# Kernel optimization log

Measured on AMD Instinct MI355X. Metric: run time of the kernel, lower is better.

Reference implementation:

```python
import math
import jax, jax.numpy as jnp
from jax import lax

D_MODEL = 1024
BATCH = 16
SEQ = 256
DEPTH = 4
DEC_BATCH = 4
DEC_SEQ = 1024
PAST_LEN = 512

GRID_W = 64
N_MIXERS = 2
N_HYENA_LAYERS = (DEPTH + N_MIXERS - 1) // N_MIXERS
N_ATTN_LAYERS = DEPTH // N_MIXERS
HEAD_DIM = 128
N_HEADS = D_MODEL // HEAD_DIM
N_KV_HEADS = 2
GROUP = N_HEADS // N_KV_HEADS
QKV_DIM = (N_HEADS + 2 * N_KV_HEADS) * HEAD_DIM
Q_BLOCK = 128
ROPE_THETA = 10000.0
D_FF = ((8 * D_MODEL + 3 * 256 - 1) // (3 * 256)) * 256
N_BANDS = 16
FILTER_EMB = 1 + 2 * N_BANDS
FILTER_HIDDEN = 64
DECAY_TARGET = 1e-2
FAST_DECAY_PCT = 0.3
SLOW_DECAY_PCT = 1.5
MIN_DECAY = math.log(DECAY_TARGET) / SLOW_DECAY_PCT
MAX_DECAY = math.log(DECAY_TARGET) / FAST_DECAY_PCT
EPS = 1e-6


def rmsnorm(x, g):
    x32 = x.astype(jnp.float32)
    y = x32 * lax.rsqrt(jnp.mean(x32 * x32, axis=-1, keepdims=True) + EPS)
    return (y * g.astype(jnp.float32)).astype(x.dtype)


def adaln(cond, w, b):
    m = jax.nn.silu(cond) @ w + b
    return jnp.split(m[..., None, :], 6, axis=-1)


def modulate(x, g, shift, scale):
    return rmsnorm(x, g) * (1.0 + scale) + shift


def short_conv3(z, w, b):
    zp = jnp.pad(z, ((0, 0), (1, 1), (0, 0)))
    return zp[:, :-2] * w[0] + zp[:, 1:-1] * w[1] + zp[:, 2:] * w[2] + b


def hyena_filters(L, w1, b1, freq, w2, b2, w3):
    f32 = jnp.float32
    t = jnp.arange(L, dtype=f32) / L
    bands = jnp.arange(1, N_BANDS + 1, dtype=f32)
    ang = 2.0 * math.pi * t[:, None] * bands[None, :]
    feats = jnp.concatenate([t[:, None], jnp.cos(ang), jnp.sin(ang)], axis=-1)
    freq = freq.astype(f32)
    h = jnp.sin(freq[0] * (feats @ w1.astype(f32) + b1.astype(f32)))
    h = jnp.sin(freq[1] * (h @ w2.astype(f32) + b2.astype(f32)))
    h = h @ w3.astype(f32)
    deltas = jnp.abs(jnp.linspace(MIN_DECAY, MAX_DECAY, D_MODEL, dtype=f32))
    window = jnp.exp(-t[:, None] * deltas[None, :])
    h_f = h[:, :D_MODEL] * window
    h_b = h[:, D_MODEL:] * window * (jnp.arange(L) > 0).astype(f32)[:, None]
    norm = jnp.sqrt(jnp.sum(h_f * h_f + h_b * h_b, axis=0, keepdims=True) + EPS)
    return h_f / norm, h_b / norm


def bidir_long_conv(u, h_f, h_b, bias):
    L = u.shape[1]
    n = 2 * L
    u32 = u.astype(jnp.float32)
    Hf = jnp.fft.rfft(h_f, n=n, axis=0)
    Hb = jnp.fft.rfft(h_b, n=n, axis=0)
    y_f = jnp.fft.irfft(jnp.fft.rfft(u32, n=n, axis=1) * Hf, n=n, axis=1)[:, :L]
    y_b = jnp.flip(jnp.fft.irfft(jnp.fft.rfft(jnp.flip(u32, axis=1), n=n, axis=1) * Hb, n=n, axis=1)[:, :L], axis=1)
    return (y_f + y_b + u32 * bias.astype(jnp.float32)).astype(u.dtype)


def hyena_mixer(h, w_in, conv_w, conv_b, f_w1, f_b1, f_freq, f_w2, f_b2, f_w3, bias, w_out):
    L = h.shape[1]
    z = short_conv3(h @ w_in, conv_w, conv_b)
    x0, x1, v = jnp.split(z, 3, axis=-1)
    h_f, h_b = hyena_filters(L, f_w1, f_b1, f_freq, f_w2, f_b2, f_w3)
    y = x0 * bidir_long_conv(x1 * v, h_f, h_b, bias)
    return y @ w_out


def qkv_heads(h, w_qkv, q_g, k_g):
    B, T, _ = h.shape
    qkv = h @ w_qkv
    q = qkv[..., :N_HEADS * HEAD_DIM].reshape(B, T, N_HEADS, HEAD_DIM)
    k = qkv[..., N_HEADS * HEAD_DIM:(N_HEADS + N_KV_HEADS) * HEAD_DIM].reshape(B, T, N_KV_HEADS, HEAD_DIM)
    v = qkv[..., (N_HEADS + N_KV_HEADS) * HEAD_DIM:].reshape(B, T, N_KV_HEADS, HEAD_DIM)
    return rmsnorm(q, q_g), rmsnorm(k, k_g), v


def axial_rope_tables(T):
    ROWS = T // GRID_W
    row = jnp.repeat(jnp.arange(ROWS), GRID_W).astype(jnp.float32)
    col = jnp.tile(jnp.arange(GRID_W), ROWS).astype(jnp.float32)
    half = HEAD_DIM // 2
    freqs = ROPE_THETA ** (-jnp.arange(0, half, 2, dtype=jnp.float32) / half)
    ang = jnp.concatenate([row[:, None] * freqs[None, :], col[:, None] * freqs[None, :]], axis=-1)
    return jnp.cos(ang), jnp.sin(ang)


def apply_rope(x, cos, sin):
    B, T, H, Dh = x.shape
    xr = x.astype(jnp.float32).reshape(B, T, H, Dh // 2, 2)
    a, b = xr[..., 0], xr[..., 1]
    c = cos[None, :, None, :]
    s = sin[None, :, None, :]
    out = jnp.stack([a * c - b * s, a * s + b * c], axis=-1)
    return out.reshape(B, T, H, Dh).astype(x.dtype)


def block_attention(q, k, v):
    B, Tq, _, _ = q.shape
    nblk = Tq // Q_BLOCK
    scale = HEAD_DIM ** -0.5
    qb = q.reshape(B, nblk, Q_BLOCK, N_KV_HEADS, GROUP, HEAD_DIM).swapaxes(0, 1)
    k32 = k.astype(jnp.float32)

    def one_block(qblk):
        s = jnp.einsum('bqkgd,bskd->bkgqs', qblk.astype(jnp.float32), k32) * scale
        p = jax.nn.softmax(s, axis=-1)
        return jnp.einsum('bkgqs,bskd->bqkgd', p.astype(v.dtype), v)

    o = lax.map(one_block, qb)
    return o.swapaxes(0, 1).reshape(B, Tq, N_HEADS * HEAD_DIM)


def swiglu(h, wg, wu, wd):
    return (jax.nn.silu(h @ wg) * (h @ wu)) @ wd


def setup_inputs(seed: int = 0) -> dict:
    key = jax.random.key(seed)
    ks = jax.random.split(key, 32)
    f32 = jnp.float32

    def nrm(k, shape, s):
        return jax.random.normal(k, shape, f32) * s

    D = D_MODEL
    NH, NA = N_HYENA_LAYERS, N_ATTN_LAYERS
    return {
        "x_prompt": nrm(ks[0], (BATCH, SEQ, D), 1.0),
        "x_sample": nrm(ks[1], (DEC_BATCH, DEC_SEQ, D), 1.0),
        "cache_k": nrm(ks[2], (DEC_BATCH, NA, PAST_LEN, N_KV_HEADS, HEAD_DIM), 1.0),
        "cache_v": nrm(ks[3], (DEC_BATCH, NA, PAST_LEN, N_KV_HEADS, HEAD_DIM), 1.0),
        "c": nrm(ks[4], (DEC_BATCH, D), 1.0),
        "c_ctx": nrm(ks[5], (D,), 1.0),
        "mod_w": nrm(ks[6], (DEPTH, D, 6 * D), 0.5 * D ** -0.5),
        "mod_b": nrm(ks[7], (DEPTH, 6 * D), 0.02),
        "norm_mix": 1.0 + nrm(ks[8], (DEPTH, D), 0.02),
        "norm_ffn": 1.0 + nrm(ks[9], (DEPTH, D), 0.02),
        "hy_w_in": nrm(ks[10], (NH, D, 3 * D), D ** -0.5),
        "hy_conv_w": nrm(ks[11], (NH, 3, 3 * D), 3 ** -0.5),
        "hy_conv_b": nrm(ks[12], (NH, 3 * D), 0.02),
        "hy_f_w1": nrm(ks[13], (NH, FILTER_EMB, FILTER_HIDDEN), FILTER_EMB ** -0.5),
        "hy_f_b1": nrm(ks[14], (NH, FILTER_HIDDEN), 0.02),
        "hy_f_freq": 1.0 + nrm(ks[15], (NH, 2, FILTER_HIDDEN), 0.02),
        "hy_f_w2": nrm(ks[16], (NH, FILTER_HIDDEN, FILTER_HIDDEN), FILTER_HIDDEN ** -0.5),
        "hy_f_b2": nrm(ks[17], (NH, FILTER_HIDDEN), 0.02),
        "hy_f_w3": nrm(ks[18], (NH, FILTER_HIDDEN, 2 * D), FILTER_HIDDEN ** -0.5),
        "hy_bias": nrm(ks[19], (NH, D), 0.1),
        "hy_w_out": nrm(ks[20], (NH, D, D), D ** -0.5),
        "at_w_qkv": nrm(ks[21], (NA, D, QKV_DIM), D ** -0.5),
        "at_q_norm": 1.0 + nrm(ks[22], (NA, HEAD_DIM), 0.02),
        "at_k_norm": 1.0 + nrm(ks[23], (NA, HEAD_DIM), 0.02),
        "at_w_out": nrm(ks[24], (NA, N_HEADS * HEAD_DIM, D), (N_HEADS * HEAD_DIM) ** -0.5),
        "ffn_w_gate": nrm(ks[25], (DEPTH, D, D_FF), D ** -0.5),
        "ffn_w_up": nrm(ks[26], (DEPTH, D, D_FF), D ** -0.5),
        "ffn_w_down": nrm(ks[27], (DEPTH, D_FF, D), D_FF ** -0.5),
        "final_norm": 1.0 + nrm(ks[28], (D,), 0.02),
    }


def reference(x_prompt, x_sample, cache_k, cache_v, c, c_ctx,
              mod_w, mod_b, norm_mix, norm_ffn,
              hy_w_in, hy_conv_w, hy_conv_b, hy_f_w1, hy_f_b1, hy_f_freq, hy_f_w2, hy_f_b2, hy_f_w3,
              hy_bias, hy_w_out,
              at_w_qkv, at_q_norm, at_k_norm, at_w_out,
              ffn_w_gate, ffn_w_up, ffn_w_down, final_norm):
    y_p = x_prompt
    y_s = x_sample
    cos_s, sin_s = axial_rope_tables(y_s.shape[1])
    new_k_list, new_v_list = [], []

    for i in range(DEPTH):
        sh_p, sc_p, g_p, sh2_p, sc2_p, g2_p = adaln(c_ctx, mod_w[i], mod_b[i])
        sh_s, sc_s, g_s, sh2_s, sc2_s, g2_s = adaln(c, mod_w[i], mod_b[i])
        h_p = modulate(y_p, norm_mix[i], sh_p, sc_p)
        h_s = modulate(y_s, norm_mix[i], sh_s, sc_s)
        j = i // N_MIXERS
        if i % N_MIXERS == 0:
            hy = (hy_w_in[j], hy_conv_w[j], hy_conv_b[j], hy_f_w1[j], hy_f_b1[j], hy_f_freq[j],
                  hy_f_w2[j], hy_f_b2[j], hy_f_w3[j], hy_bias[j], hy_w_out[j])
            m_p = hyena_mixer(h_p, *hy)
            m_s = hyena_mixer(h_s, *hy)
        else:
            q_p, k_p, v_p = qkv_heads(h_p, at_w_qkv[j], at_q_norm[j], at_k_norm[j])
            new_k_list.append(k_p)
            new_v_list.append(v_p)
            m_p = block_attention(q_p, k_p, v_p) @ at_w_out[j]
            q_s, k_s, v_s = qkv_heads(h_s, at_w_qkv[j], at_q_norm[j], at_k_norm[j])
            q_s = apply_rope(q_s, cos_s, sin_s)
            k_s = apply_rope(k_s, cos_s, sin_s)
            k_all = jnp.concatenate([k_s, cache_k[:, j]], axis=1)
            v_all = jnp.concatenate([v_s, cache_v[:, j]], axis=1)
            m_s = block_attention(q_s, k_all, v_all) @ at_w_out[j]
        y_p = y_p + g_p * m_p
        y_s = y_s + g_s * m_s
        f_p = modulate(y_p, norm_ffn[i], sh2_p, sc2_p)
        f_s = modulate(y_s, norm_ffn[i], sh2_s, sc2_s)
        y_p = y_p + g2_p * swiglu(f_p, ffn_w_gate[i], ffn_w_up[i], ffn_w_down[i])
        y_s = y_s + g2_s * swiglu(f_s, ffn_w_gate[i], ffn_w_up[i], ffn_w_down[i])

    y_prompt = rmsnorm(y_p, final_norm)
    y_sample = rmsnorm(y_s, final_norm)
    new_k = jnp.stack(new_k_list, axis=1)
    new_v = jnp.stack(new_v_list, axis=1)
    return (y_prompt, y_sample, new_k, new_v)
```

## Files before the change

kernel.hip:

```cpp
#include <hip/hip_runtime.h>
#include <hip/hip_cooperative_groups.h>
#include <cstdio>
#include <cstdint>
namespace cg = cooperative_groups;

typedef unsigned short bf16_t;
typedef short bf16x8 __attribute__((ext_vector_type(8)));
typedef float f32x4 __attribute__((ext_vector_type(4)));
typedef unsigned u32x4 __attribute__((ext_vector_type(4)));
typedef float f32x16 __attribute__((ext_vector_type(16)));

constexpr int D = 1024, MTOK = 8192, NPR = 4096;
constexpr int DFF = 2816, QKVD = 1536;
constexpr float EPS = 1e-6f;
constexpr float MIN_DECAY = -3.0701134573253944f, MAX_DECAY = -15.350567286626972f;

constexpr size_t MiB = 1u << 20;
constexpr size_t WS_MOD = 1 * MiB, WS_MODP = 2 * MiB, WS_FSQP = 6 * MiB, WS_RNORM = 7 * MiB, WS_FILT = 8 * MiB;
constexpr size_t WS_WIN = 28 * MiB, WS_WHO = 40 * MiB, WS_WQKV = 44 * MiB, WS_WAO = 50 * MiB, WS_WGU = 54 * MiB, WS_WDN = 98 * MiB;
constexpr size_t WS_Y = 120 * MiB, WS_XN = 152 * MiB, WS_R = 168 * MiB;
constexpr size_t WS_ZT = WS_R, WS_YG = WS_R + 48 * MiB, WS_P1 = WS_R + 64 * MiB;
constexpr size_t WS_QKV = WS_R, WS_Q = WS_R + 24 * MiB, WS_KP = WS_R + 40 * MiB, WS_VP = WS_R + 42 * MiB, WS_O = WS_R + 44 * MiB;
constexpr size_t WS_H = WS_R;
constexpr size_t WS_KS = WS_R + 96 * MiB, WS_VS = WS_R + 102 * MiB, WS_FRG = WS_R + 108 * MiB, WS_END = WS_R + 130 * MiB;
constexpr size_t FRG_J = 11 * MiB / 2, FRG_L1 = (size_t)1024 * (4 * 256 + 40);
constexpr size_t FILT_J = 10 * MiB / 4;
constexpr size_t FILT_L1 = 1024 * 512;

constexpr int LDS_BYTES = 147456;

struct Params {
  const float* in[29];
  float* out;
  unsigned char* ws;
  int ph_lo, ph_hi;
};
enum { I_XP = 0, I_XS, I_CK, I_CV, I_C, I_CCTX, I_MODW, I_MODB, I_NMIX, I_NFFN, I_HWIN, I_HCW, I_HCB, I_FW1, I_FB1, I_FFREQ, I_FW2, I_FB2, I_FW3,
       I_HBIAS, I_HWOUT, I_WQKV, I_QN, I_KN, I_WAO, I_WG, I_WU, I_WD, I_FN };

__device__ __forceinline__ bf16_t f2bf(float f) { unsigned u = __float_as_uint(f); u += 0x7FFFu + ((u >> 16) & 1u); return (bf16_t)(u >> 16); }
__device__ __forceinline__ float bf2f(bf16_t b) { return __uint_as_float(((unsigned)b) << 16); }
__device__ __forceinline__ unsigned pack2(float lo, float hi) { return (unsigned)f2bf(lo) | ((unsigned)f2bf(hi) << 16); }
__device__ __forceinline__ float wave_sum(float v) {
#pragma unroll
  for (int o = 32; o >= 1; o >>= 1) v += __shfl_xor(v, o);
  return v;
}
__device__ __forceinline__ float wave_max(float v) {
#pragma unroll
  for (int o = 32; o >= 1; o >>= 1) v = fmaxf(v, __shfl_xor(v, o));
  return v;
}
__device__ __forceinline__ int tidx() { int t = threadIdx.x; asm volatile("" : "+v"(t)); return t; }
__device__ __forceinline__ int cond_of(int m) { return m < NPR ? 4 : ((m - NPR) >> 10); }
__device__ __forceinline__ float silu_f(float x) { return x / (1.f + expf(-x)); }
__device__ __forceinline__ float sin_rev(float r) { return __builtin_amdgcn_sinf(r - rintf(r)); }
__device__ __forceinline__ float cos_rev(float r) { return __builtin_amdgcn_cosf(r - rintf(r)); }
constexpr float INV_2PI = 0.15915494309189535f;

struct TileDesc { const float* src; bf16_t* dst; int K, N, k0, n0, mode; };
constexpr int NT_WIN = 2 * 16 * 24, NT_WHO = 2 * 16 * 8, NT_WQKV = 2 * 16 * 12, NT_WAO = 2 * 16 * 8, NT_G = 4 * 16 * 22, NT_DN = 4 * 44 * 8;
constexpr int NT_CVT = NT_WIN + NT_WHO + NT_WQKV + NT_WAO + 2 * NT_G + NT_DN;
__device__ __forceinline__ TileDesc cvt_decode(const Params& p, int t) {
  TileDesc d;
  if (t < NT_WIN) { const int l = t / (16 * 24), r = t % (16 * 24); d.src = p.in[I_HWIN] + (size_t)l * D * 3072; d.dst = (bf16_t*)(p.ws + WS_WIN) + (size_t)l * 3072 * D; d.K = D; d.N = 3072; d.k0 = (r / 24) * 64; d.n0 = (r % 24) * 128; d.mode = 0; return d; }
  t -= NT_WIN;
  if (t < NT_WHO) { const int l = t / 128, r = t % 128; d.src = p.in[I_HWOUT] + (size_t)l * D * D; d.dst = (bf16_t*)(p.ws + WS_WHO) + (size_t)l * D * D; d.K = D; d.N = D; d.k0 = (r / 8) * 64; d.n0 = (r % 8) * 128; d.mode = 0; return d; }
  t -= NT_WHO;
  if (t < NT_WQKV) { const int l = t / (16 * 12), r = t % (16 * 12); d.src = p.in[I_WQKV] + (size_t)l * D * QKVD; d.dst = (bf16_t*)(p.ws + WS_WQKV) + (size_t)l * QKVD * D; d.K = D; d.N = QKVD; d.k0 = (r / 12) * 64; d.n0 = (r % 12) * 128; d.mode = 0; return d; }
  t -= NT_WQKV;
  if (t < NT_WAO) { const int l = t / 128, r = t % 128; d.src = p.in[I_WAO] + (size_t)l * D * D; d.dst = (bf16_t*)(p.ws + WS_WAO) + (size_t)l * D * D; d.K = D; d.N = D; d.k0 = (r / 8) * 64; d.n0 = (r % 8) * 128; d.mode = 0; return d; }
  t -= NT_WAO;
  if (t < 2 * NT_G) { const int up = t >= NT_G ? 1 : 0; t -= up * NT_G; const int l = t / (16 * 22), r = t % (16 * 22);
    d.src = p.in[up ? I_WU : I_WG] + (size_t)l * D * DFF; d.dst = (bf16_t*)(p.ws + WS_WGU) + (size_t)l * 2 * DFF * D; d.K = D; d.N = DFF; d.k0 = (r / 22) * 64; d.n0 = (r % 22) * 128; d.mode = 1 + up; return d; }
  t -= 2 * NT_G;
  { const int l = t / (44 * 8), r = t % (44 * 8); d.src = p.in[I_WD] + (size_t)l * DFF * D; d.dst = (bf16_t*)(p.ws + WS_WDN) + (size_t)l * D * DFF; d.K = DFF; d.N = D; d.k0 = (r / 8) * 64; d.n0 = (r % 8) * 128; d.mode = 0; return d; }
}
__device__ __forceinline__ void cvt_load(const TileDesc& d, int tid, f32x4 (&v)[4]) {
  const int r = tid >> 5, c4 = (tid & 31) * 4;
#pragma unroll
  for (int h = 0; h < 4; ++h) v[h] = *(const f32x4*)(d.src + (size_t)(d.k0 + r + 16 * h) * d.N + d.n0 + c4);
}
__device__ void cvt_all(const Params& p, float* tile  ) {
  const int tid = tidx(), G = gridDim.x;
  int t = blockIdx.x;
  if (t >= NT_CVT) return;
  TileDesc cur = cvt_decode(p, t);
  f32x4 v[4];
  cvt_load(cur, tid, v);
  for (;;) {
    __syncthreads();
    {
      const int r = tid >> 5, c4 = (tid & 31) * 4;
#pragma unroll
      for (int h = 0; h < 4; ++h) { float* q = tile + (r + 16 * h) * 129 + c4; q[0] = v[h][0]; q[1] = v[h][1]; q[2] = v[h][2]; q[3] = v[h][3]; }
    }
    const int tn = t + G; const bool has = tn < NT_CVT;
    TileDesc nx = cur;
    if (has) { nx = cvt_decode(p, tn); cvt_load(nx, tid, v); }
    __syncthreads();
    {
      const int n = tid >> 2, kc = (tid & 3) * 16;
      u32x4 w0, w1;
      w0.x = pack2(tile[(kc + 0) * 129 + n], tile[(kc + 1) * 129 + n]); w0.y = pack2(tile[(kc + 2) * 129 + n], tile[(kc + 3) * 129 + n]);
      w0.z = pack2(tile[(kc + 4) * 129 + n], tile[(kc + 5) * 129 + n]); w0.w = pack2(tile[(kc + 6) * 129 + n], tile[(kc + 7) * 129 + n]);
      w1.x = pack2(tile[(kc + 8) * 129 + n], tile[(kc + 9) * 129 + n]); w1.y = pack2(tile[(kc + 10) * 129 + n], tile[(kc + 11) * 129 + n]);
      w1.z = pack2(tile[(kc + 12) * 129 + n], tile[(kc + 13) * 129 + n]); w1.w = pack2(tile[(kc + 14) * 129 + n], tile[(kc + 15) * 129 + n]);
      const int ng = cur.n0 + n;
      const int row = cur.mode == 0 ? ng : ((ng >> 7) * 256 + (ng & 127) + (cur.mode == 2 ? 128 : 0));
      bf16_t* o = cur.dst + (size_t)row * cur.K + cur.k0 + kc;
      *(u32x4*)o = w0; *(u32x4*)(o + 8) = w1;
    }
    if (!has) break;
    cur = nx; t = tn;
  }
  __syncthreads();
}

constexpr int NT_MOD = 4 * 3 * 16;
__device__ void task_mod(const Params& p, int t, float* sl  ) {
  const int tid = tidx();
  const int l = t / 48, rem = t % 48, cb = rem / 16, kc = rem % 16;
  __syncthreads();
  if (tid < 320) {
    const int j = tid >> 6, k = kc * 64 + (tid & 63);
    const float x = j < 4 ? p.in[I_C][j * D + k] : p.in[I_CCTX][k];
    sl[tid] = silu_f(x);
  }
  __syncthreads();
  const int n = cb * 2048 + tid * 4;
  const float* w = p.in[I_MODW] + ((size_t)l * D + kc * 64) * 6144 + n;
  f32x4 a0 = {0.f, 0.f, 0.f, 0.f}, a1 = a0, a2 = a0, a3 = a0, a4 = a0;
#pragma unroll 8
  for (int k = 0; k < 64; ++k) {
    const f32x4 wv = *(const f32x4*)(w + (size_t)k * 6144);
    a0 += wv * sl[k]; a1 += wv * sl[64 + k]; a2 += wv * sl[128 + k]; a3 += wv * sl[192 + k]; a4 += wv * sl[256 + k];
  }
  float* o = (float*)(p.ws + WS_ZT) + ((size_t)(kc * 4 + l) * 5) * 6144 + n;
  *(f32x4*)o = a0; *(f32x4*)(o + 6144) = a1; *(f32x4*)(o + 2 * 6144) = a2; *(f32x4*)(o + 3 * 6144) = a3; *(f32x4*)(o + 4 * 6144) = a4;
}

constexpr int NT_FILT = 320;
constexpr int FL_H1 = 0, FL_H2 = 4160, FL_W1 = 8320, FL_W2 = FL_W1 + 2112, FL_W3 = FL_W2 + 4096, FL_END = FL_W3 + 16384;
__device__ void task_filt(const Params& p, int t, float* fl) {
  const int tid = tidx(), lane = tid & 63, wid = __builtin_amdgcn_readfirstlane(tid >> 6);
  const int combo = t >> 3, nchunk = t & 7;
  const int j = combo / 20, r = combo % 20;
  const int lsel = r < 4 ? 0 : 1, tchunk = r < 4 ? r : r - 4, L = lsel ? 1024 : 256;
  const int tt = lane, tpos = tchunk * 64 + tt;
  const float tn = (float)tpos / (float)L;
  float* h1 = fl + FL_H1; float* h2 = fl + FL_H2; float* w1 = fl + FL_W1; float* w2 = fl + FL_W2; float* w3 = fl + FL_W3;
  const float* b1 = p.in[I_FB1] + j * 64; const float* fr = p.in[I_FFREQ] + j * 128; const float* b2 = p.in[I_FB2] + j * 64;
  __syncthreads();
  {
    const f32x4* g1 = (const f32x4*)(p.in[I_FW1] + (size_t)j * 33 * 64); const f32x4* g2 = (const f32x4*)(p.in[I_FW2] + (size_t)j * 64 * 64);
    const float* g3 = p.in[I_FW3] + (size_t)j * 64 * 2048 + nchunk * 256;
    for (int i = tid; i < 528; i += 512) ((f32x4*)w1)[i] = g1[i];
    for (int i = tid; i < 1024; i += 512) ((f32x4*)w2)[i] = g2[i];
#pragma unroll
    for (int h = 0; h < 8; ++h) { const int i = tid + 512 * h, v = i >> 6, c4 = (i & 63) * 4; *(f32x4*)(w3 + v * 256 + c4) = *(const f32x4*)(g3 + (size_t)v * 2048 + c4); }
  }
  __syncthreads();
  const int u0 = wid * 8;
  {
    float acc[8];
#pragma unroll
    for (int uu = 0; uu < 8; ++uu) acc[uu] = tn * w1[u0 + uu];
// ... 49 lines not shown
#pragma unroll
  for (int q = 0; q < 32; ++q) h1[(wid * 32 + q) * 65 + lane] = acc[q];
  __syncthreads();
  if (tid < 256) { float s = 0.f; for (int k = 0; k < 64; ++k) s += h1[tid * 65 + ((k + tid) & 63)]; fsq[nchunk * 256 + tid] = s; }
}

__device__ void phase_p0(const Params& p, unsigned char* lds) {
  float* fl = (float*)lds;
  const int G = gridDim.x, b = blockIdx.x, tid = tidx();
  for (int t = b; t < NT_FILT + NT_MOD; t += G) {
    __syncthreads();
    if (t < NT_FILT) task_filt(p, t, fl);
    else task_mod(p, t - NT_FILT, fl);
  }
  cvt_all(p, fl);
  {
    f32x4* Y = (f32x4*)(p.ws + WS_Y);
    const f32x4* xp = (const f32x4*)p.in[I_XP]; const f32x4* xs = (const f32x4*)p.in[I_XS];
    const int half = NPR * D / 4;
    for (int i = b * 512 + tid; i < 2 * half; i += G * 512) Y[i] = i < half ? xp[i] : xs[i - half];
  }
  {
    bf16_t* KS = (bf16_t*)(p.ws + WS_KS); bf16_t* VS = (bf16_t*)(p.ws + WS_VS);
    const int n = 4 * 2 * 512 * 256;
    for (int i = b * 512 + tid; i < n; i += G * 512) {
      const int e = i & 255, pos = (i >> 8) & 511, j = (i >> 17) & 1, bb = i >> 18;
      const size_t o = ((size_t)(j * 4 + bb) * 1536 + 1024 + pos) * 256 + e;
      KS[o] = f2bf(p.in[I_CK][i]); VS[o] = f2bf(p.in[I_CV][i]);
    }
  }
}

__device__ void phase_p0b(const Params& p) {
  const int G = gridDim.x, b = blockIdx.x, tid = tidx();
  float* MOD = (float*)(p.ws + WS_MOD); const float* MP = (const float*)(p.ws + WS_ZT);
  for (int i = b * 512 + tid; i < 4 * 5 * 6144; i += G * 512) {
    const int n = i % 6144, l = i / (5 * 6144);
    float s = p.in[I_MODB][l * 6144 + n];
#pragma unroll
    for (int kc = 0; kc < 16; ++kc) s += MP[(size_t)kc * (4 * 5 * 6144) + i];
    MOD[i] = s;
  }
  float* RN = (float*)(p.ws + WS_RNORM); const float* FS = (const float*)(p.ws + WS_FSQP);
  for (int i = b * 512 + tid; i < 4096; i += G * 512) {
    const int c = i & 1023, jl = i >> 10, nch = (jl & 1) ? 16 : 4;
    float s = 0.f;
    for (int ch = 0; ch < nch; ++ch) s += FS[((size_t)jl * 16 + ch) * 2048 + c] + FS[((size_t)jl * 16 + ch) * 2048 + 1024 + c];
    RN[i] = 1.f / sqrtf(s + EPS);
  }
}

__device__ void phase_nm(const Params& p, int layer, int which, bool addp) {
  const int lane = tidx() & 63, wid = tidx() >> 6;
  float* Y = (float*)(p.ws + WS_Y); const float* P1 = (const float*)(p.ws + WS_P1); bf16_t* XN = (bf16_t*)(p.ws + WS_XN);
  const float* g = p.in[which ? I_NFFN : I_NMIX] + layer * D;
  for (int m = blockIdx.x * 8 + wid; m < MTOK; m += gridDim.x * 8) {
    float* y = Y + (size_t)m * D;
    f32x4 v[4]; float ss = 0.f;
#pragma unroll
    for (int i = 0; i < 4; ++i) { v[i] = *(const f32x4*)(y + i * 256 + lane * 4);
      if (addp) { v[i] += *(const f32x4*)(P1 + (size_t)m * D + i * 256 + lane * 4); *(f32x4*)(y + i * 256 + lane * 4) = v[i]; }
      ss += v[i][0] * v[i][0] + v[i][1] * v[i][1] + v[i][2] * v[i][2] + v[i][3] * v[i][3]; }
    ss = wave_sum(ss);
    const float r = rsqrtf(ss * (1.f / D) + EPS);
    const float* mod = (const float*)(p.ws + WS_MOD) + (size_t)(layer * 5 + cond_of(m)) * 6144 + which * 3072;
#pragma unroll
    for (int i = 0; i < 4; ++i) {
      const int k = i * 256 + lane * 4;
      const f32x4 gg = *(const f32x4*)(g + k), sh = *(const f32x4*)(mod + k), sc = *(const f32x4*)(mod + 1024 + k);
      float o[4];
#pragma unroll
      for (int e = 0; e < 4; ++e) o[e] = (v[i][e] * r * gg[e]) * (1.f + sc[e]) + sh[e];
      uint2 w; w.x = pack2(o[0], o[1]); w.y = pack2(o[2], o[3]);
      *(uint2*)(XN + (size_t)m * D + k) = w;
    }
  }
}

__device__ void phase_final(const Params& p) {
  const int lane = tidx() & 63, wid = tidx() >> 6;
  const float* Y = (const float*)(p.ws + WS_Y);
  const float* g = p.in[I_FN];
  for (int m = blockIdx.x * 8 + wid; m < MTOK; m += gridDim.x * 8) {
    const float* y = Y + (size_t)m * D;
    f32x4 v[4]; float ss = 0.f;
#pragma unroll
    for (int i = 0; i < 4; ++i) { v[i] = *(const f32x4*)(y + i * 256 + lane * 4) + *(const f32x4*)((const float*)(p.ws + WS_P1) + (size_t)m * D + i * 256 + lane * 4);
      ss += v[i][0] * v[i][0] + v[i][1] * v[i][1] + v[i][2] * v[i][2] + v[i][3] * v[i][3]; }
    ss = wave_sum(ss);
    const float r = rsqrtf(ss * (1.f / D) + EPS);
#pragma unroll
    for (int i = 0; i < 4; ++i) {
      const int k = i * 256 + lane * 4;
      const f32x4 gg = *(const f32x4*)(g + k);
      f32x4 o; o[0] = v[i][0] * r * gg[0]; o[1] = v[i][1] * r * gg[1]; o[2] = v[i][2] * r * gg[2]; o[3] = v[i][3] * r * gg[3];
      *(f32x4*)(p.out + (size_t)m * D + k) = o;
    }
  }
}


namespace pg8 {
#define PG8_LAS __attribute__((address_space(3)))
constexpr int BM = 256, BK = 64, HALF = 128, HTB = HALF * BK * 2, STAGE_BYTES = 8 * HTB, NXCD = 8, WGM = 8;
__host__ __device__ __forceinline__ int lds_byte(int r, int c) { const int st = (r >> 4) * 2 + (c >> 5), rr = r & 15, cc = c & 31, ob = rr * 64 + cc * 2; return st * 1024 + (ob ^ (((ob >> 9) & 1) << 5)); }
__host__ __device__ __forceinline__ void stage_rc(int b, int& R, int& C) { const int st = b / 1024, sb = b % 1024, swz = sb ^ (((sb >> 9) & 1) << 5); R = (st >> 1) * 16 + swz / 64; C = (st & 1) * 32 + (swz % 64) / 2; }
__host__ __device__ __forceinline__ int perm32(int rho) { const int n = rho >> 4, i = rho & 15; return 8 * (i >> 2) + 4 * n + (i & 3); }
struct Unit { int pm, pn, ks; };
struct Gemm { const bf16_t* A; const bf16_t* Bt; int M, N, K, ld; };
struct StaticOrder {
    int nM, nN, nwg, G, c, KS;
    __device__ void init(int M, int N, int KS_, int G_, int c_) { nM = M / BM; KS = KS_; nN = (N / BM) * KS_; nwg = nM * nN; G = G_; c = c_; }
    __device__ bool next(int i, Unit& u) const {
        const long L = (long)i * G + c; if (L >= nwg) return false;
        int wgid = (int)L; { const int q = nwg / NXCD, r = nwg % NXCD, xcd = wgid % NXCD, off = wgid / NXCD; wgid = (xcd < r ? xcd * (q + 1) : r * (q + 1) + (xcd - r) * q) + off; }
        const int nig = WGM * nN, gid = wgid / nig, fm = gid * WGM, gsz = (nM - fm) < WGM ? (nM - fm) : WGM;
        u.pm = fm + ((wgid % nig) % gsz); const int pn2 = (wgid % nig) / gsz; u.pn = pn2 / KS; u.ks = pn2 % KS; return true;
    }
    __device__ __forceinline__ void a_ready(const Unit&) const {}
    __device__ __forceinline__ void done(const Unit&) const {}
};
__device__ __forceinline__ unsigned cvt_pk_bf16(float lo, float hi) { unsigned r; asm volatile("v_cvt_pk_bf16_f32 %0, %1, %2" : "=v"(r) : "v"(lo), "v"(hi)); return r; }
struct EpiBf16 {
    static constexpr bool PERM = true, AFTER_DRAIN = false;
    bf16_t* O; int ldc;
    __device__ __forceinline__ void operator()(const f32x4 (&acc)[2][2][4][2], const Unit& u, int wr, int wc, int fr, int fq) const {
        const int row0 = u.pm * BM + wr * 64 + fr, col0 = u.pn * BM + wc * 32 + 8 * fq;
#pragma unroll
        for (int ai = 0; ai < 2; ++ai)
#pragma unroll
            for (int m = 0; m < 4; ++m) { bf16_t* rowp = O + (size_t)(row0 + ai * HALF + m * 16) * ldc + col0;
#pragma unroll
                for (int bj = 0; bj < 2; ++bj) { const f32x4 v0 = acc[ai][bj][m][0], v1 = acc[ai][bj][m][1];
                    u32x4 w; w.x = cvt_pk_bf16(v0[0], v0[1]); w.y = cvt_pk_bf16(v0[2], v0[3]); w.z = cvt_pk_bf16(v1[0], v1[1]); w.w = cvt_pk_bf16(v1[2], v1[3]);
                    *(u32x4*)(rowp + bj * HALF) = w; } }
    }
};
struct EpiSwiglu {
    static constexpr bool PERM = true, AFTER_DRAIN = false;
    bf16_t* H;
    __device__ __forceinline__ void operator()(const f32x4 (&acc)[2][2][4][2], const Unit& u, int wr, int wc, int fr, int fq) const {
        const int row0 = u.pm * BM + wr * 64 + fr, col0 = u.pn * HALF + wc * 32 + 8 * fq;
#pragma unroll
        for (int ai = 0; ai < 2; ++ai)
#pragma unroll
            for (int m = 0; m < 4; ++m) {
                float h[8];
#pragma unroll
                for (int n = 0; n < 2; ++n)
#pragma unroll
                    for (int e = 0; e < 4; ++e) { const float gv = acc[ai][0][m][n][e], uv = acc[ai][1][m][n][e]; h[4 * n + e] = gv * __builtin_amdgcn_rcpf(1.f + __expf(-gv)) * uv; }
                u32x4 w; w.x = cvt_pk_bf16(h[0], h[1]); w.y = cvt_pk_bf16(h[2], h[3]); w.z = cvt_pk_bf16(h[4], h[5]); w.w = cvt_pk_bf16(h[6], h[7]);
                *(u32x4*)(H + (size_t)(row0 + ai * HALF + m * 16) * DFF + col0) = w; }
    }
};
struct EpiGate {
    static constexpr bool PERM = false, AFTER_DRAIN = false;
    float* Y; float* P1; const float* gate;
    __device__ __forceinline__ void operator()(const f32x4 (&acc)[2][2][4][2], const Unit& u, int wr, int wc, int fr, int fq) const {
        const int row0 = u.pm * BM + wr * 64 + fr, col0 = u.pn * BM + wc * 32 + 4 * fq;
        const bool rmw = u.ks == 0;
        float* const dstb = rmw ? Y : P1;
#pragma unroll
        for (int ai = 0; ai < 2; ++ai)
#pragma unroll
            for (int m = 0; m < 4; ++m) { const int row = row0 + ai * HALF + m * 16; const float* gp = gate + cond_of(row) * 6144 + col0; float* yp = dstb + (size_t)row * D + col0;
                f32x4 v[4];
#pragma unroll
                for (int q = 0; q < 4; ++q) { const int o = (q >> 1) * HALF + (q & 1) * 16; v[q] = acc[ai][q >> 1][m][q & 1] * *(const f32x4*)(gp + o); }
                if (rmw) {
#pragma unroll
                    for (int q = 0; q < 4; ++q) { const int o = (q >> 1) * HALF + (q & 1) * 16; v[q] += *(const f32x4*)(yp + o); }
                }
#pragma unroll
                for (int q = 0; q < 4; ++q) { const int o = (q >> 1) * HALF + (q & 1) * 16; *(f32x4*)(yp + o) = v[q]; }
                asm volatile("" ::: "memory");
            }
    }
};
template <class Epi, class Sched, bool ALIGN_EPI = false, bool SP2 = false>
__device__ __forceinline__ void gemm_phase(PG8_LAS unsigned char* lds, const Gemm g, const Sched& S, const Epi& E) {
    int tid_ = tidx();
    const int tid = tid_, wid = __builtin_amdgcn_readfirstlane(tid >> 6), lane = tid & 63, wr = wid >> 2, wc = wid & 3, fr = lane & 15, fq = lane >> 4;
    const int K = g.ld, nt = g.K / BK;
    unsigned voffA[2], voffB[2];
#pragma unroll
    for (int i = 0; i < 2; ++i) { int R, C; stage_rc(tid * 16 + i * 8192, R, C); const int Rb = Epi::PERM ? ((R & ~31) + perm32(R & 31)) : R;
        voffA[i] = (unsigned)(R * K + C) * 2u; voffB[i] = (unsigned)(Rb * K + C) * 2u; }
    const size_t kstep = (size_t)(BK * 2);
    const size_t hstep = (size_t)HALF * K * 2;
    const size_t tstep = 2 * hstep;
    const unsigned ldsw = (unsigned)wid * 1024u;
    const int aoff = lds_byte(wr * 64 + fr, fq * 8), boff = lds_byte(wc * 32 + fr, fq * 8);
#define PG8_SA(b, h) (((b) * 2 + (h)) * HTB)
#define PG8_SB(b, h) ((4 + (b) * 2 + (h)) * HTB)
#define PG8_STAGE(bufoff, gbase, voff) do { _Pragma("unroll") for (int _i = 0; _i < 2; ++_i) \
        __builtin_amdgcn_global_load_lds((const unsigned*)((const char*)(gbase) + (voff)[_i]), (PG8_LAS unsigned*)(lds + (bufoff) + ldsw + _i * 8192), 16, 0, 0); } while (0)
#define PG8_LDA(dst, b, h) do { _Pragma("unroll") for (int m = 0; m < 4; ++m) _Pragma("unroll") for (int k = 0; k < 2; ++k) dst[m][k] = *(const PG8_LAS bf16x8*)(lds + PG8_SA(b, h) + aoff + m * 2048 + k * 1024); } while (0)
#define PG8_LDB(dst, b, h) do { _Pragma("unroll") for (int n = 0; n < 2; ++n) _Pragma("unroll") for (int k = 0; k < 2; ++k) dst[n][k] = *(const PG8_LAS bf16x8*)(lds + PG8_SB(b, h) + boff + n * 2048 + k * 1024); } while (0)
#define PG8_MMA(ai, bj, At, Bt) do { __builtin_amdgcn_s_setprio(1); _Pragma("unroll") for (int m = 0; m < 4; ++m) _Pragma("unroll") for (int n = 0; n < 2; ++n) _Pragma("unroll") for (int k = 0; k < 2; ++k) \
        acc[ai][bj][m][n] = __builtin_amdgcn_mfma_f32_16x16x32_bf16(Bt[n][k], At[m][k], acc[ai][bj][m][n], 0, 0, 0); __builtin_amdgcn_s_setprio(0); } while (0)
#define PG8_WAIT_V(n) asm volatile("s_waitcnt vmcnt(" #n ")" ::: "memory")
#define PG8_WAIT_L(n) asm volatile("s_waitcnt lgkmcnt(" #n ")" ::: "memory")
#define PG8_BAR __builtin_amdgcn_s_barrier()
#define PG8_SCHED __builtin_amdgcn_sched_barrier(0)
    Unit cur, nxt; int ui = 0;
    if (!S.next(0, cur)) return;
    f32x4 acc[2][2][4][2];
#pragma unroll
    for (int a = 0; a < 2; ++a)
#pragma unroll
        for (int b = 0; b < 2; ++b)
#pragma unroll
            for (int m = 0; m < 4; ++m)
#pragma unroll
                for (int n = 0; n < 2; ++n) acc[a][b][m][n] = (f32x4){0.f, 0.f, 0.f, 0.f};
    bf16x8 At[4][2], B0[2][2], B1[2][2];
    const size_t ksb = (size_t)g.K * 2; const char* cA = (const char*)g.A + (size_t)cur.pm * tstep + cur.ks * ksb; const char* cB = (const char*)g.Bt + (size_t)cur.pn * tstep + cur.ks * ksb;
    S.a_ready(cur);
    if constexpr (SP2) {
        PG8_STAGE(PG8_SB(0, 0), cB, voffB); PG8_STAGE(PG8_SB(0, 1), cB + hstep, voffB); PG8_STAGE(PG8_SA(0, 0), cA, voffA); PG8_STAGE(PG8_SA(0, 1), cA + hstep, voffA);
        if (wr == 1) PG8_BAR;
        PG8_WAIT_V(2); PG8_BAR;
        PG8_STAGE(PG8_SB(1, 0), cB + kstep, voffB); PG8_STAGE(PG8_SA(1, 0), cA + kstep, voffA); PG8_STAGE(PG8_SB(1, 1), cB + hstep + kstep, voffB);
        PG8_WAIT_V(6); PG8_BAR;
    } else {
        PG8_STAGE(PG8_SB(0, 0), cB, voffB); PG8_STAGE(PG8_SA(0, 0), cA, voffA); PG8_STAGE(PG8_SB(0, 1), cB + hstep, voffB); PG8_STAGE(PG8_SA(0, 1), cA + hstep, voffA);
        if (wr == 1) PG8_BAR;
        PG8_WAIT_V(4); PG8_BAR;
        PG8_STAGE(PG8_SB(1, 0), cB + kstep, voffB); PG8_STAGE(PG8_SA(1, 0), cA + kstep, voffA); PG8_STAGE(PG8_SB(1, 1), cB + hstep + kstep, voffB);
// ... 412 lines not shown
        if ((++sp & 255u) == 0u) { if (xb_ld(&bar[XB_TMO])) break; if (sp > XB_SPIN_CAP) { atomicAdd(&bar[XB_TMO], 1u); break; } }
    }
    nloc = mine > 0u ? mine : 1u; nx = cnt > 0u ? cnt : 1u;
}

__device__ __forceinline__ void xcd_barrier(const XcdBarrier& b) {
    asm volatile("s_waitcnt vmcnt(0)" ::: "memory");
    __syncthreads();
    if (threadIdx.x == 0) {
        unsigned* bar = b.bar;
        __builtin_amdgcn_s_waitcnt(0);
        unsigned nloc = b.st[0], nx = b.st[1];
        if (nloc == 0u) { xcd_barrier_complete(bar, b.x, nloc, nx); b.st[0] = nloc; b.st[1] = nx; }
        const unsigned old = xb_add(&bar[XB_XSUB(b.x)], 1u);
        const unsigned gen = old / nloc;
        if (old + 1u == (gen + 1u) * nloc) {
            __builtin_amdgcn_fence(__ATOMIC_RELEASE, "agent");
            asm volatile("s_waitcnt vmcnt(0)" ::: "memory");
            const unsigned og = xb_add(&bar[XB_TOP], 1u);
            const unsigned tg = og / nx;
            if (og + 1u == (tg + 1u) * nx) xb_add(&bar[XB_TOPGEN], 1u);
            else XB_SPIN(xb_ld(&bar[XB_TOPGEN]) == tg, bar);
            __builtin_amdgcn_fence(__ATOMIC_ACQUIRE, "agent");
            xb_add(&bar[XB_XGEN(b.x)], 1u);
            asm volatile("s_waitcnt vmcnt(0)" ::: "memory");
        } else {
            XB_SPIN(xb_ld(&bar[XB_XGEN(b.x)]) == gen, bar);
            __builtin_amdgcn_fence(__ATOMIC_ACQUIRE, "agent");
            asm volatile("s_waitcnt vmcnt(0)" ::: "memory");
        }
    }
    __syncthreads();
}

__global__ void __launch_bounds__(512, 2) mega(Params p) {
  extern __shared__ __attribute__((aligned(16))) unsigned char lds[];
  cg::grid_group grid = cg::this_grid();
  volatile LAS unsigned* xst = (volatile LAS unsigned*)((LAS unsigned char*)lds + (LDS_BYTES - 16));
  if (threadIdx.x < 4) xst[threadIdx.x] = 0u;
  __syncthreads();
  const XcdBarrier xbar = xcd_barrier_post((unsigned*)p.ws, xst);
  int ph = 0;
#define RUN(stmt) do { if (ph >= p.ph_lo && ph < p.ph_hi) { stmt; if (ph + 1 < p.ph_hi) { if (ph == 0) grid.sync(); else xcd_barrier(xbar); } } ++ph; } while (0)
  bf16_t* XN = (bf16_t*)(p.ws + WS_XN); float* Y = (float*)(p.ws + WS_Y); const float* MOD = (const float*)(p.ws + WS_MOD);
  RUN(phase_p0(p, lds));
  RUN(phase_p0b(p));
#pragma unroll 1
  for (int l = 0; l < 4; ++l) {
    const int j = l >> 1;
    RUN(phase_nm(p, l, 0, l > 0));
    if ((l & 1) == 0) {
      RUN(gemm_run(lds, (const bf16_t*)(p.ws + WS_WIN) + (size_t)j * 3072 * D, XN, 3072, MTOK, D, 1, pg8::EpiBf16{(bf16_t*)(p.ws + WS_ZT), MTOK}));
      RUN(phase_lc(p, j, lds));
      RUN(gemm_run(lds, (const bf16_t*)(p.ws + WS_YG), (const bf16_t*)(p.ws + WS_WHO) + (size_t)j * D * D, MTOK, D, D, 2, pg8::EpiGate{Y, (float*)(p.ws + WS_P1), MOD + (size_t)l * 5 * 6144 + 2048}));
    } else {
      RUN(gemm_run(lds, XN, (const bf16_t*)(p.ws + WS_WQKV) + (size_t)j * QKVD * D, MTOK, QKVD, D, 1, pg8::EpiBf16{(bf16_t*)(p.ws + WS_QKV), QKVD}));
      RUN(phase_qkvpost(p, j));
      RUN(phase_att(p, j, lds));
      RUN(gemm_run(lds, (const bf16_t*)(p.ws + WS_O), (const bf16_t*)(p.ws + WS_WAO) + (size_t)j * D * D, MTOK, D, D, 2, pg8::EpiGate{Y, (float*)(p.ws + WS_P1), MOD + (size_t)l * 5 * 6144 + 2048}));
    }
    RUN(phase_nm(p, l, 1, true));
    RUN(gemm_run(lds, XN, (const bf16_t*)(p.ws + WS_WGU) + (size_t)l * 2 * DFF * D, MTOK, 2 * DFF, D, 1, pg8::EpiSwiglu{(bf16_t*)(p.ws + WS_H)}));
    RUN(gemm_run(lds, (const bf16_t*)(p.ws + WS_H), (const bf16_t*)(p.ws + WS_WDN) + (size_t)l * D * DFF, MTOK, D, DFF, 2, pg8::EpiGate{Y, (float*)(p.ws + WS_P1), MOD + (size_t)l * 5 * 6144 + 5 * 1024}));
  }
  RUN(phase_final(p));
#undef RUN
}
constexpr int N_PHASES = 2 + 2 * 7 + 2 * 8 + 1;


extern "C" void kernel_launch(void* const* d_in, const int* in_sizes, int n_in, void* d_out, int out_size, void* d_ws, size_t ws_size, hipStream_t stream) {
  static int grid = 0;
  if (grid == 0) {
    if (n_in != 29 || ws_size < WS_END) { fprintf(stderr, "kernel_launch: n_in %d ws %zu (need 29, >= %zu)\n", n_in, ws_size, (size_t)WS_END); grid = -1; return; }
    int dev = 0, cus = 0, per_cu = 0;
    hipGetDevice(&dev);
    hipDeviceGetAttribute(&cus, hipDeviceAttributeMultiprocessorCount, dev);
    if (hipFuncSetAttribute((const void*)mega, hipFuncAttributeMaxDynamicSharedMemorySize, LDS_BYTES) != hipSuccess) { fprintf(stderr, "kernel_launch: hipFuncSetAttribute failed\n"); grid = -1; return; }
    hipOccupancyMaxActiveBlocksPerMultiprocessor(&per_cu, (const void*)mega, 512, LDS_BYTES);
    if (per_cu < 1) { fprintf(stderr, "kernel_launch: occupancy query says %d blocks per CU\n", per_cu); per_cu = 1; }
    grid = cus * per_cu;
  }
  if (grid < 0) return;
  Params p{};
  for (int i = 0; i < 29; ++i) p.in[i] = (const float*)d_in[i];
  p.out = (float*)d_out; p.ws = (unsigned char*)d_ws;

  if (hipMemsetAsync(d_ws, 0, 16384, stream) != hipSuccess) { fprintf(stderr, "kernel_launch: memset of the barrier words failed\n"); return; }
  p.ph_lo = 0; p.ph_hi = N_PHASES;
  void* args[] = {&p};
  hipError_t e = hipLaunchCooperativeKernel((const void*)mega, dim3(grid), dim3(512), args, LDS_BYTES, stream);
  if (e != hipSuccess) fprintf(stderr, "cooperative launch failed: %s (grid %d)\n", hipGetErrorString(e), grid);

}
```

Baseline: 1.668 ms.

## Write split-K GEMM partials as bf16 halves and fold residual add into norm

The gated split-K epilogue no longer read-modify-writes the fp32 residual. Each K-split now writes its gated partial as bf16 into its own half of the P1 buffer, and the following norm and final phases add both halves into Y. This removes fp32 RMW traffic and the Y read from the GEMM epilogue, and enables the PERM column layout for wider bf16 stores. Separately, the weight-conversion loop double-buffers two LDS tiles to overlap loads with stores. The trade-off is reduced precision of the residual contributions (bf16 rounding) and extra reads in the norm phases.

```diff
diff --git a/kernel.hip b/kernel.hip
--- a/kernel.hip
+++ b/kernel.hip
@@ -20,6 +20,7 @@
 constexpr size_t WS_WIN = 28 * MiB, WS_WHO = 40 * MiB, WS_WQKV = 44 * MiB, WS_WAO = 50 * MiB, WS_WGU = 54 * MiB, WS_WDN = 98 * MiB;
 constexpr size_t WS_Y = 120 * MiB, WS_XN = 152 * MiB, WS_R = 168 * MiB;
 constexpr size_t WS_ZT = WS_R, WS_YG = WS_R + 48 * MiB, WS_P1 = WS_R + 64 * MiB;
+constexpr size_t P1_HALF = (size_t)MTOK * D;
 constexpr size_t WS_QKV = WS_R, WS_Q = WS_R + 24 * MiB, WS_KP = WS_R + 40 * MiB, WS_VP = WS_R + 42 * MiB, WS_O = WS_R + 44 * MiB;
 constexpr size_t WS_H = WS_R;
 constexpr size_t WS_KS = WS_R + 96 * MiB, WS_VS = WS_R + 102 * MiB, WS_FRG = WS_R + 108 * MiB, WS_END = WS_R + 130 * MiB;
@@ -81,38 +82,49 @@
 #pragma unroll
   for (int h = 0; h < 4; ++h) v[h] = *(const f32x4*)(d.src + (size_t)(d.k0 + r + 16 * h) * d.N + d.n0 + c4);
 }
-__device__ void cvt_all(const Params& p, float* tile  ) {
+__device__ __forceinline__ void cvt_to_lds(float* tile, int tid, const f32x4 (&v)[4]) {
+  const int r = tid >> 5, c4 = (tid & 31) * 4;
+#pragma unroll
+  for (int h = 0; h < 4; ++h) { float* q = tile + (r + 16 * h) * 129 + c4; q[0] = v[h][0]; q[1] = v[h][1]; q[2] = v[h][2]; q[3] = v[h][3]; }
+}
+__device__ __forceinline__ void cvt_store(const TileDesc& cur, const float* tile, int tid) {
+  const int n = tid >> 2, kc = (tid & 3) * 16;
+  u32x4 w0, w1;
+  w0.x = pack2(tile[(kc + 0) * 129 + n], tile[(kc + 1) * 129 + n]); w0.y = pack2(tile[(kc + 2) * 129 + n], tile[(kc + 3) * 129 + n]);
+  w0.z = pack2(tile[(kc + 4) * 129 + n], tile[(kc + 5) * 129 + n]); w0.w = pack2(tile[(kc + 6) * 129 + n], tile[(kc + 7) * 129 + n]);
+  w1.x = pack2(tile[(kc + 8) * 129 + n], tile[(kc + 9) * 129 + n]); w1.y = pack2(tile[(kc + 10) * 129 + n], tile[(kc + 11) * 129 + n]);
+  w1.z = pack2(tile[(kc + 12) * 129 + n], tile[(kc + 13) * 129 + n]); w1.w = pack2(tile[(kc + 14) * 129 + n], tile[(kc + 15) * 129 + n]);
+  const int ng = cur.n0 + n;
+  const int row = cur.mode == 0 ? ng : ((ng >> 7) * 256 + (ng & 127) + (cur.mode == 2 ? 128 : 0));
+  bf16_t* o = cur.dst + (size_t)row * cur.K + cur.k0 + kc;
+  *(u32x4*)o = w0; *(u32x4*)(o + 8) = w1;
+}
+__device__ void cvt_all(const Params& p, float* lds_f) {
   const int tid = tidx(), G = gridDim.x;
-  int t = blockIdx.x;
-  if (t >= NT_CVT) return;
-  TileDesc cur = cvt_decode(p, t);
-  f32x4 v[4];
-  cvt_load(cur, tid, v);
-  for (;;) {
-    __syncthreads();
-    {
-      const int r = tid >> 5, c4 = (tid & 31) * 4;
-#pragma unroll
-      for (int h = 0; h < 4; ++h) { float* q = tile + (r + 16 * h) * 129 + c4; q[0] = v[h][0]; q[1] = v[h][1]; q[2] = v[h][2]; q[3] = v[h][3]; }
-    }
-    const int tn = t + G; const bool has = tn < NT_CVT;
-    TileDesc nx = cur;
-    if (has) { nx = cvt_decode(p, tn); cvt_load(nx, tid, v); }
-    __syncthreads();
-    {
-      const int n = tid >> 2, kc = (tid & 3) * 16;
-      u32x4 w0, w1;
-      w0.x = pack2(tile[(kc + 0) * 129 + n], tile[(kc + 1) * 129 + n]); w0.y = pack2(tile[(kc + 2) * 129 + n], tile[(kc + 3) * 129 + n]);
-      w0.z = pack2(tile[(kc + 4) * 129 + n], tile[(kc + 5) * 129 + n]); w0.w = pack2(tile[(kc + 6) * 129 + n], tile[(kc + 7) * 129 + n]);
-      w1.x = pack2(tile[(kc + 8) * 129 + n], tile[(kc + 9) * 129 + n]); w1.y = pack2(tile[(kc + 10) * 129 + n], tile[(kc + 11) * 129 + n]);
-      w1.z = pack2(tile[(kc + 12) * 129 + n], tile[(kc + 13) * 129 + n]); w1.w = pack2(tile[(kc + 14) * 129 + n], tile[(kc + 15) * 129 + n]);
-      const int ng = cur.n0 + n;
-      const int row = cur.mode == 0 ? ng : ((ng >> 7) * 256 + (ng & 127) + (cur.mode == 2 ? 128 : 0));
-      bf16_t* o = cur.dst + (size_t)row * cur.K + cur.k0 + kc;
-      *(u32x4*)o = w0; *(u32x4*)(o + 8) = w1;
-    }
-    if (!has) break;
-    cur = nx; t = tn;
+  float* tileA = lds_f; float* tileB = lds_f + 64 * 129 + 64;
+  const int t0 = blockIdx.x;
+  if (t0 >= NT_CVT) return;
+  TileDesc d0 = cvt_decode(p, t0), d1 = d0;
+  f32x4 va[4], vb[4];
+  cvt_load(d0, tid, va);
+  const bool has1 = t0 + G < NT_CVT;
+  if (has1) { d1 = cvt_decode(p, t0 + G); cvt_load(d1, tid, vb); }
+  __syncthreads();
+  for (int t = t0;; t += 2 * G) {
+    cvt_to_lds(tileA, tid, va);
+    const TileDesc ca = d0;
+    const bool hasA = t + 2 * G < NT_CVT;
+    if (hasA) { d0 = cvt_decode(p, t + 2 * G); cvt_load(d0, tid, va); }
+    __syncthreads();
+    cvt_store(ca, tileA, tid);
+    if (t + G >= NT_CVT) break;
+    cvt_to_lds(tileB, tid, vb);
+    const TileDesc cb = d1;
+    const bool hasB = t + 3 * G < NT_CVT;
+    if (hasB) { d1 = cvt_decode(p, t + 3 * G); cvt_load(d1, tid, vb); }
+    __syncthreads();
+    cvt_store(cb, tileB, tid);
+    if (!hasA) break;
   }
   __syncthreads();
 }
@@ -268,14 +280,17 @@
 
 __device__ void phase_nm(const Params& p, int layer, int which, bool addp) {
   const int lane = tidx() & 63, wid = tidx() >> 6;
-  float* Y = (float*)(p.ws + WS_Y); const float* P1 = (const float*)(p.ws + WS_P1); bf16_t* XN = (bf16_t*)(p.ws + WS_XN);
+  float* Y = (float*)(p.ws + WS_Y); const bf16_t* P1 = (const bf16_t*)(p.ws + WS_P1); bf16_t* XN = (bf16_t*)(p.ws + WS_XN);
   const float* g = p.in[which ? I_NFFN : I_NMIX] + layer * D;
   for (int m = blockIdx.x * 8 + wid; m < MTOK; m += gridDim.x * 8) {
     float* y = Y + (size_t)m * D;
     f32x4 v[4]; float ss = 0.f;
 #pragma unroll
     for (int i = 0; i < 4; ++i) { v[i] = *(const f32x4*)(y + i * 256 + lane * 4);
-      if (addp) { v[i] += *(const f32x4*)(P1 + (size_t)m * D + i * 256 + lane * 4); *(f32x4*)(y + i * 256 + lane * 4) = v[i]; }
+      if (addp) { const uint2 pa = *(const uint2*)(P1 + (size_t)m * D + i * 256 + lane * 4), pb = *(const uint2*)(P1 + P1_HALF + (size_t)m * D + i * 256 + lane * 4);
+        v[i][0] += __uint_as_float(pa.x << 16) + __uint_as_float(pb.x << 16); v[i][1] += __uint_as_float(pa.x & 0xFFFF0000u) + __uint_as_float(pb.x & 0xFFFF0000u);
+        v[i][2] += __uint_as_float(pa.y << 16) + __uint_as_float(pb.y << 16); v[i][3] += __uint_as_float(pa.y & 0xFFFF0000u) + __uint_as_float(pb.y & 0xFFFF0000u);
+        *(f32x4*)(y + i * 256 + lane * 4) = v[i]; }
       ss += v[i][0] * v[i][0] + v[i][1] * v[i][1] + v[i][2] * v[i][2] + v[i][3] * v[i][3]; }
     ss = wave_sum(ss);
     const float r = rsqrtf(ss * (1.f / D) + EPS);
@@ -301,7 +316,10 @@
     const float* y = Y + (size_t)m * D;
     f32x4 v[4]; float ss = 0.f;
 #pragma unroll
-    for (int i = 0; i < 4; ++i) { v[i] = *(const f32x4*)(y + i * 256 + lane * 4) + *(const f32x4*)((const float*)(p.ws + WS_P1) + (size_t)m * D + i * 256 + lane * 4);
+    for (int i = 0; i < 4; ++i) { v[i] = *(const f32x4*)(y + i * 256 + lane * 4);
+      { const bf16_t* P1 = (const bf16_t*)(p.ws + WS_P1); const uint2 pa = *(const uint2*)(P1 + (size_t)m * D + i * 256 + lane * 4), pb = *(const uint2*)(P1 + P1_HALF + (size_t)m * D + i * 256 + lane * 4);
+        v[i][0] += __uint_as_float(pa.x << 16) + __uint_as_float(pb.x << 16); v[i][1] += __uint_as_float(pa.x & 0xFFFF0000u) + __uint_as_float(pb.x & 0xFFFF0000u);
+        v[i][2] += __uint_as_float(pa.y << 16) + __uint_as_float(pb.y << 16); v[i][3] += __uint_as_float(pa.y & 0xFFFF0000u) + __uint_as_float(pb.y & 0xFFFF0000u); }
       ss += v[i][0] * v[i][0] + v[i][1] * v[i][1] + v[i][2] * v[i][2] + v[i][3] * v[i][3]; }
     ss = wave_sum(ss);
     const float r = rsqrtf(ss * (1.f / D) + EPS);
@@ -371,27 +389,19 @@
     }
 };
 struct EpiGate {
-    static constexpr bool PERM = false, AFTER_DRAIN = false;
-    float* Y; float* P1; const float* gate;
+    static constexpr bool PERM = true, AFTER_DRAIN = false;
+    bf16_t* P; const float* gate;
     __device__ __forceinline__ void operator()(const f32x4 (&acc)[2][2][4][2], const Unit& u, int wr, int wc, int fr, int fq) const {
-        const int row0 = u.pm * BM + wr * 64 + fr, col0 = u.pn * BM + wc * 32 + 4 * fq;
-        const bool rmw = u.ks == 0;
-        float* const dstb = rmw ? Y : P1;
+        const int row0 = u.pm * BM + wr * 64 + fr, col0 = u.pn * BM + wc * 32 + 8 * fq;
+        bf16_t* const dstb = P + (size_t)u.ks * P1_HALF;
 #pragma unroll
         for (int ai = 0; ai < 2; ++ai)
 #pragma unroll
-            for (int m = 0; m < 4; ++m) { const int row = row0 + ai * HALF + m * 16; const float* gp = gate + cond_of(row) * 6144 + col0; float* yp = dstb + (size_t)row * D + col0;
-                f32x4 v[4];
-#pragma unroll
-                for (int q = 0; q < 4; ++q) { const int o = (q >> 1) * HALF + (q & 1) * 16; v[q] = acc[ai][q >> 1][m][q & 1] * *(const f32x4*)(gp + o); }
-                if (rmw) {
-#pragma unroll
-                    for (int q = 0; q < 4; ++q) { const int o = (q >> 1) * HALF + (q & 1) * 16; v[q] += *(const f32x4*)(yp + o); }
-                }
-#pragma unroll
-                for (int q = 0; q < 4; ++q) { const int o = (q >> 1) * HALF + (q & 1) * 16; *(f32x4*)(yp + o) = v[q]; }
-                asm volatile("" ::: "memory");
-            }
+            for (int m = 0; m < 4; ++m) { const int row = row0 + ai * HALF + m * 16; const float* gp = gate + cond_of(row) * 6144 + col0; bf16_t* rowp = dstb + (size_t)row * D + col0;
+#pragma unroll
+                for (int bj = 0; bj < 2; ++bj) { const f32x4 v0 = acc[ai][bj][m][0] * *(const f32x4*)(gp + bj * HALF), v1 = acc[ai][bj][m][1] * *(const f32x4*)(gp + bj * HALF + 4);
+                    u32x4 w; w.x = cvt_pk_bf16(v0[0], v0[1]); w.y = cvt_pk_bf16(v0[2], v0[3]); w.z = cvt_pk_bf16(v1[0], v1[1]); w.w = cvt_pk_bf16(v1[2], v1[3]);
+                    *(u32x4*)(rowp + bj * HALF) = w; } }
     }
 };
 template <class Epi, class Sched, bool ALIGN_EPI = false, bool SP2 = false>
@@ -910,16 +920,16 @@
     if ((l & 1) == 0) {
       RUN(gemm_run(lds, (const bf16_t*)(p.ws + WS_WIN) + (size_t)j * 3072 * D, XN, 3072, MTOK, D, 1, pg8::EpiBf16{(bf16_t*)(p.ws + WS_ZT), MTOK}));
       RUN(phase_lc(p, j, lds));
-      RUN(gemm_run(lds, (const bf16_t*)(p.ws + WS_YG), (const bf16_t*)(p.ws + WS_WHO) + (size_t)j * D * D, MTOK, D, D, 2, pg8::EpiGate{Y, (float*)(p.ws + WS_P1), MOD + (size_t)l * 5 * 6144 + 2048}));
+      RUN(gemm_run(lds, (const bf16_t*)(p.ws + WS_YG), (const bf16_t*)(p.ws + WS_WHO) + (size_t)j * D * D, MTOK, D, D, 2, pg8::EpiGate{(bf16_t*)(p.ws + WS_P1), MOD + (size_t)l * 5 * 6144 + 2048}));
     } else {
       RUN(gemm_run(lds, XN, (const bf16_t*)(p.ws + WS_WQKV) + (size_t)j * QKVD * D, MTOK, QKVD, D, 1, pg8::EpiBf16{(bf16_t*)(p.ws + WS_QKV), QKVD}));
       RUN(phase_qkvpost(p, j));
       RUN(phase_att(p, j, lds));
-      RUN(gemm_run(lds, (const bf16_t*)(p.ws + WS_O), (const bf16_t*)(p.ws + WS_WAO) + (size_t)j * D * D, MTOK, D, D, 2, pg8::EpiGate{Y, (float*)(p.ws + WS_P1), MOD + (size_t)l * 5 * 6144 + 2048}));
+      RUN(gemm_run(lds, (const bf16_t*)(p.ws + WS_O), (const bf16_t*)(p.ws + WS_WAO) + (size_t)j * D * D, MTOK, D, D, 2, pg8::EpiGate{(bf16_t*)(p.ws + WS_P1), MOD + (size_t)l * 5 * 6144 + 2048}));
     }
     RUN(phase_nm(p, l, 1, true));
     RUN(gemm_run(lds, XN, (const bf16_t*)(p.ws + WS_WGU) + (size_t)l * 2 * DFF * D, MTOK, 2 * DFF, D, 1, pg8::EpiSwiglu{(bf16_t*)(p.ws + WS_H)}));
-    RUN(gemm_run(lds, (const bf16_t*)(p.ws + WS_H), (const bf16_t*)(p.ws + WS_WDN) + (size_t)l * D * DFF, MTOK, D, DFF, 2, pg8::EpiGate{Y, (float*)(p.ws + WS_P1), MOD + (size_t)l * 5 * 6144 + 5 * 1024}));
+    RUN(gemm_run(lds, (const bf16_t*)(p.ws + WS_H), (const bf16_t*)(p.ws + WS_WDN) + (size_t)l * D * DFF, MTOK, D, DFF, 2, pg8::EpiGate{(bf16_t*)(p.ws + WS_P1), MOD + (size_t)l * 5 * 6144 + 5 * 1024}));
   }
   RUN(phase_final(p));
 #undef RUN
```

Result: faster. 1.538 ms (-7.8%).
